# Kernel optimization log

Measured on AMD Instinct MI355X. Metric: run time of the kernel, lower is better.

Reference implementation:

```python
import jax, jax.numpy as jnp
from jax import lax

D_MODEL = 1024
BATCH = 32
SEQ = 256
DEPTH = 2
DEC_BATCH = 8
DEC_SEQ = 2048
PAST_LEN = 512

GRID_W = 64
CHUNK = 128
Q_BLOCK = 128
A_WIDTH = D_MODEL // 2
A_GROUPS = 4
A_GC = A_WIDTH // A_GROUPS
HEAD_DIM = 64
N_Q = (D_MODEL // 2) // HEAD_DIM
N_KV = N_Q // 4
GQA = N_Q // N_KV
Q_W = N_Q * HEAD_DIM
KV_W = N_KV * HEAD_DIM
ROPE_THETA = 10000.0
C_HEAD = 64
C_WIDTH = D_MODEL // 2
C_HEADS = C_WIDTH // C_HEAD
DECAY_LORA = 64
AAA_LORA = 64
GATE_LORA = 128
N_DIR = 2
RWKV_FEAT = 3 * C_WIDTH + DECAY_LORA + AAA_LORA
GN_EPS = 64e-5
N_BRANCH = 3
D_FF = 4 * D_MODEL
ALPHA = (2 * DEPTH) ** 0.25
BETA = (8 * DEPTH) ** -0.25
IN_SIZES = (A_WIDTH, A_WIDTH, Q_W, KV_W, KV_W, 3 * C_WIDTH, N_DIR * (DECAY_LORA + AAA_LORA), GATE_LORA, N_BRANCH * D_MODEL)
IN_COLS = A_WIDTH * 2 + Q_W + 2 * KV_W + 3 * C_WIDTH + N_DIR * (DECAY_LORA + AAA_LORA) + GATE_LORA + N_BRANCH * D_MODEL


def _split_cols(x, sizes):
    out, start = [], 0
    for s in sizes:
        out.append(x[..., start:start + s])
        start += s
    return out


def _layer_norm(x, g, b, eps=1e-5):
    xf = x.astype(jnp.float32)
    mu = jnp.mean(xf, -1, keepdims=True)
    var = jnp.mean(jnp.square(xf - mu), -1, keepdims=True)
    return ((xf - mu) * lax.rsqrt(var + eps)).astype(x.dtype) * g + b


def _rms_norm(x, g, eps=1e-6):
    xf = x.astype(jnp.float32)
    return (xf * lax.rsqrt(jnp.mean(xf * xf, -1, keepdims=True) + eps)).astype(x.dtype) * g


def _axial_rope(x):
    L = x.shape[1]
    rows = L // GRID_W
    row = jnp.repeat(jnp.arange(rows, dtype=jnp.float32), GRID_W)
    col = jnp.tile(jnp.arange(GRID_W, dtype=jnp.float32), rows)
    half = HEAD_DIM // 2
    inv_freq = ROPE_THETA ** (-jnp.arange(0, half, 2, dtype=jnp.float32) / half)
    xf = x.astype(jnp.float32)

    def rot(xp, pos):
        ang = pos[:, None] * inv_freq[None, :]
        cos = jnp.cos(ang)[None, :, None, :]
        sin = jnp.sin(ang)[None, :, None, :]
        x1, x2 = xp[..., :half // 2], xp[..., half // 2:]
        return jnp.concatenate([x1 * cos - x2 * sin, x2 * cos + x1 * sin], -1)

    out = jnp.concatenate([rot(xf[..., :half], row), rot(xf[..., half:], col)], -1)
    return out.astype(x.dtype)


def _blocked_attention(q, k, v):
    B, Lq = q.shape[0], q.shape[1]
    nb = Lq // Q_BLOCK
    qb = jnp.moveaxis(q.reshape(B, nb, Q_BLOCK, N_KV, GQA, HEAD_DIM), 1, 0)
    scale = HEAD_DIM ** -0.5

    def one_block(qblk):
        s = jnp.einsum('bqhgd,bkhd->bhgqk', qblk, k).astype(jnp.float32) * scale
        p = jax.nn.softmax(s, axis=-1).astype(v.dtype)
        return jnp.einsum('bhgqk,bkhd->bqhgd', p, v)

    o = lax.map(one_block, qb)
    return jnp.moveaxis(o, 0, 1).reshape(B, Lq, Q_W)


def _chunk_spatial_gate(u, v, ln_g, ln_b, w_s, b_s):
    B, L, _ = u.shape
    vn = _layer_norm(v, ln_g, ln_b).reshape(B, L // CHUNK, CHUNK, A_GROUPS, A_GC)
    s = jnp.einsum('gpq,bnqgc->bnpgc', w_s, vn) + b_s.T[None, None, :, :, None]
    return u * s.reshape(B, L, A_WIDTH)


def _token_shift(f, mu, reverse):
    zero = jnp.zeros_like(f[:, :1])
    nb = jnp.concatenate([f[:, 1:], zero], 1) if reverse else jnp.concatenate([zero, f[:, :-1]], 1)
    return f + mu * (nb - f)


def _wkv_scan(r, w, k, v, a, b, s0, reverse):
    xs = tuple(jnp.moveaxis(t.astype(jnp.float32), 1, 0) for t in (r, w, k, v, a, b))

    def step(S, xt):
        r_t, w_t, k_t, v_t, a_t, b_t = xt
        sa = jnp.einsum('bhvk,bhk->bhv', S, a_t)
        S = S * w_t[:, :, None, :] + sa[..., None] * b_t[:, :, None, :] + v_t[..., None] * k_t[:, :, None, :]
        return S, jnp.einsum('bhvk,bhk->bhv', S, r_t)

    s_fin, ys = lax.scan(step, s0.astype(jnp.float32), xs, reverse=reverse)
    return jnp.moveaxis(ys, 0, 1).astype(r.dtype), s_fin


def _rwkv_mix(rkv, lora, g_down, s0, P, l):
    B, L, _ = rkv.shape
    hs = lambda t: t.reshape(B, L, C_HEADS, C_HEAD)
    k_k = P['rwkv_k_k'][l].reshape(C_HEADS, C_HEAD)
    k_a = P['rwkv_k_a'][l].reshape(C_HEADS, C_HEAD)
    y_sum, bonus_sum, finals = 0.0, 0.0, []
    for d in range(N_DIR):
        f = _token_shift(jnp.concatenate([rkv, lora[:, :, d]], -1), P['rwkv_mu'][l, d], reverse=(d == 1))
        r, k, v, wd, ad = _split_cols(f, (C_WIDTH, C_WIDTH, C_WIDTH, DECAY_LORA, AAA_LORA))
        w_log = (-jax.nn.softplus(-(P['rwkv_w0'][l, d] + jnp.tanh(wd) @ P['rwkv_w2'][l, d])) - 0.5).astype(jnp.float32)
        decay = hs(jnp.exp(-jnp.exp(w_log)))
        a = hs(jax.nn.sigmoid(P['rwkv_a0'][l, d] + ad @ P['rwkv_a2'][l, d]))
        r, k, v = hs(r), hs(k), hs(v)
        kk = k * k_k
        kk = kk / jnp.maximum(jnp.sqrt(jnp.sum(jnp.square(kk.astype(jnp.float32)), -1, keepdims=True)), 1e-12).astype(kk.dtype)
        k_mod = k * (1 + (a - 1) * k_a)
        y, s_fin = _wkv_scan(r, decay, k_mod, v, -kk, kk * a, s0[:, d], reverse=(d == 1))
        y_sum = y_sum + y
        bonus_sum = bonus_sum + jnp.sum(r * k_mod * P['rwkv_r_k'][l], -1, keepdims=True) * v
        finals.append(s_fin)
    yf = y_sum.astype(jnp.float32)
    mu = jnp.mean(yf, -1, keepdims=True)
    var = jnp.mean(jnp.square(yf - mu), -1, keepdims=True)
    gn = ((yf - mu) * lax.rsqrt(var + GN_EPS)).astype(rkv.dtype).reshape(B, L, C_WIDTH)
    gn = gn * P['rwkv_lnx_g'][l] + P['rwkv_lnx_b'][l]
    g = jax.nn.sigmoid(g_down) @ P['rwkv_g2'][l]
    out = (gn + bonus_sum.reshape(B, L, C_WIDTH)) * g
    return out, jnp.stack(finals, axis=1)


def _trunk_layer(x, cvec, P, l, ctx):
    B, L, _ = x.shape
    latent = ctx is not None
    mod = (jax.nn.silu(cvec) @ P['w_ada'][l] + P['b_ada'][l])[:, None, :]
    sh1, sc1, g1, sh2, sc2, g2 = jnp.split(mod, 6, axis=-1)
    h = x * (1 + sc1) + sh1
    proj = h @ P['w_in'][l]
    uA, vA, q, k, v, rkv, lora, g_down, g_log = _split_cols(proj, IN_SIZES)
    oA = _chunk_spatial_gate(uA, vA, P['sgu_ln_g'][l], P['sgu_ln_b'][l], P['sgu_w'][l], P['sgu_b'][l])
    q = _rms_norm(q.reshape(B, L, N_Q, HEAD_DIM), P['q_norm'][l])
    k = _rms_norm(k.reshape(B, L, N_KV, HEAD_DIM), P['k_norm'][l])
    v = v.reshape(B, L, N_KV, HEAD_DIM)
    if latent:
        ctx_k, ctx_v, ctx_s = ctx
        q_r, k_r = _axial_rope(q), _axial_rope(k)
        oB = _blocked_attention(q_r, jnp.concatenate([ctx_k, k_r], 1), jnp.concatenate([ctx_v, v], 1))
        s0 = ctx_s
    else:
        oB = _blocked_attention(q, k, v)
        s0 = jnp.zeros((B, N_DIR, C_HEADS, C_HEAD, C_HEAD), jnp.float32)
    oC, s_fin = _rwkv_mix(rkv, lora.reshape(B, L, N_DIR, DECAY_LORA + AAA_LORA), g_down, s0, P, l)
    branches = jnp.stack([oA, oB, oC], axis=2)
    p = jnp.einsum('bljc,jcd->bljd', branches, P['w_branch'][l])
    gates = jax.nn.sigmoid(g_log.reshape(B, L, N_BRANCH, D_MODEL))
    mixed = jnp.sum(gates * p, axis=2) @ P['w_out'][l]
    x = _layer_norm(ALPHA * x + g1 * mixed, P['ln1_g'][l], P['ln1_b'][l])
    h = x * (1 + sc2) + sh2
    f = jnp.square(jax.nn.relu(h @ P['w_up'][l])) @ P['w_down'][l]
    x = _layer_norm(ALPHA * x + g2 * f, P['ln2_g'][l], P['ln2_b'][l])
    if latent:
        return x
    return x, (k, v, s_fin.astype(x.dtype))


def setup_inputs(seed: int = 0) -> dict:
    key = jax.random.key(seed)
    ks = iter(jax.random.split(key, 48))
    nrm = lambda shape, s=1.0: s * jax.random.normal(next(ks), shape, jnp.float32)
    return {
        'x_prompt': nrm((BATCH, SEQ, D_MODEL)),
        'x_sample': nrm((DEC_BATCH, DEC_SEQ, D_MODEL)),
        'cache_k': nrm((DEC_BATCH, DEPTH, PAST_LEN, N_KV, HEAD_DIM)),
        'cache_v': nrm((DEC_BATCH, DEPTH, PAST_LEN, N_KV, HEAD_DIM)),
        'state_wkv': nrm((DEC_BATCH, DEPTH, N_DIR, C_HEADS, C_HEAD, C_HEAD), 0.5),
        'c': nrm((DEC_BATCH, D_MODEL)),
        'c_ctx': nrm((D_MODEL,)),
        'w_ada': nrm((DEPTH, D_MODEL, 6 * D_MODEL), 0.5 * D_MODEL ** -0.5),
        'b_ada': nrm((DEPTH, 6 * D_MODEL), 0.01),
        'w_in': nrm((DEPTH, D_MODEL, IN_COLS), D_MODEL ** -0.5),
        'sgu_ln_g': 1.0 + nrm((DEPTH, A_WIDTH), 0.02),
        'sgu_ln_b': nrm((DEPTH, A_WIDTH), 0.02),
        'sgu_w': nrm((DEPTH, A_GROUPS, CHUNK, CHUNK), 0.5 * CHUNK ** -0.5),
        'sgu_b': 1.0 + nrm((DEPTH, A_GROUPS, CHUNK), 0.02),
        'q_norm': 1.0 + nrm((DEPTH, HEAD_DIM), 0.02),
        'k_norm': 1.0 + nrm((DEPTH, HEAD_DIM), 0.02),
        'rwkv_mu': jax.random.uniform(next(ks), (DEPTH, N_DIR, RWKV_FEAT), jnp.float32),
        'rwkv_w0': nrm((DEPTH, N_DIR, C_WIDTH), 0.5),
        'rwkv_w2': nrm((DEPTH, N_DIR, DECAY_LORA, C_WIDTH), 0.3 * DECAY_LORA ** -0.5),
        'rwkv_a0': nrm((DEPTH, N_DIR, C_WIDTH), 0.1),
        'rwkv_a2': nrm((DEPTH, N_DIR, AAA_LORA, C_WIDTH), 0.5 * AAA_LORA ** -0.5),
        'rwkv_k_k': 0.85 + nrm((DEPTH, C_WIDTH), 0.02),
        'rwkv_k_a': 1.0 + nrm((DEPTH, C_WIDTH), 0.02),
        'rwkv_r_k': nrm((DEPTH, C_HEADS, C_HEAD), 0.1),
        'rwkv_g2': nrm((DEPTH, GATE_LORA, C_WIDTH), GATE_LORA ** -0.5),
        'rwkv_lnx_g': 1.0 + nrm((DEPTH, C_WIDTH), 0.02),
        'rwkv_lnx_b': nrm((DEPTH, C_WIDTH), 0.02),
        'w_branch': nrm((DEPTH, N_BRANCH, C_WIDTH, D_MODEL), BETA * C_WIDTH ** -0.5),
        'w_out': nrm((DEPTH, D_MODEL, D_MODEL), BETA * D_MODEL ** -0.5),
        'ln1_g': 1.0 + nrm((DEPTH, D_MODEL), 0.02),
        'ln1_b': nrm((DEPTH, D_MODEL), 0.02),
        'w_up': nrm((DEPTH, D_MODEL, D_FF), D_MODEL ** -0.5),
        'w_down': nrm((DEPTH, D_FF, D_MODEL), BETA * D_FF ** -0.5),
        'ln2_g': 1.0 + nrm((DEPTH, D_MODEL), 0.02),
        'ln2_b': nrm((DEPTH, D_MODEL), 0.02),
    }


def reference(x_prompt, x_sample, cache_k, cache_v, state_wkv, c, c_ctx, w_ada, b_ada, w_in, sgu_ln_g, sgu_ln_b, sgu_w, sgu_b, q_norm, k_norm, rwkv_mu, rwkv_w0, rwkv_w2, rwkv_a0, rwkv_a2, rwkv_k_k, rwkv_k_a, rwkv_r_k, rwkv_g2, rwkv_lnx_g, rwkv_lnx_b, w_branch, w_out, ln1_g, ln1_b, w_up, w_down, ln2_g, ln2_b):
    P = dict(w_ada=w_ada, b_ada=b_ada, w_in=w_in, sgu_ln_g=sgu_ln_g, sgu_ln_b=sgu_ln_b, sgu_w=sgu_w, sgu_b=sgu_b,
             q_norm=q_norm, k_norm=k_norm, rwkv_mu=rwkv_mu, rwkv_w0=rwkv_w0, rwkv_w2=rwkv_w2, rwkv_a0=rwkv_a0,
# ... rest of the reference not shown
```

## Files before the change

### kernel.hip

```cpp
#include <hip/hip_runtime.h>
#include <hip/hip_cooperative_groups.h>
#include <cstdio>
namespace cg = cooperative_groups;

typedef unsigned short u16;
typedef __attribute__((ext_vector_type(8))) short bf16x8;
typedef __attribute__((ext_vector_type(4))) short bf16x4;
typedef __attribute__((ext_vector_type(4))) float f32x4;

#define DEV __device__ __forceinline__

constexpr int TCTX = 8192, TLAT = 16384, TT = 24576;
constexpr float ALPHA = 1.41421356237309515f;
constexpr float GN_EPS = 64e-5f;
constexpr int NTHR = 256;

constexpr size_t OFF_MOD = 0;
constexpr size_t OFF_COEF = 524288;
constexpr size_t OFF_CTR = 516096;
constexpr size_t OFF_W = 2101248;
constexpr size_t W_UP = 0, W_DOWN = 4194304, W_IN = 8388608, W_BR = 15335424, W_OUT = 16908288,
                 W_SGU = 17956864, W_W2 = 18022400, W_A2 = 18087936, W_G2 = 18153472, W_TOTAL = 18219008;
constexpr size_t OFF_KC = OFF_W + W_TOTAL * 2;
constexpr size_t KC_LAT = 1048576;
// ... 623 lines not shown
      *(bf16x8*)(Vs + r * 72 + cc) = rv[i];
    }
    __syncthreads();
    if (kt + 1 < nt) {
      const int key0 = (kt + 1) * 64;
#pragma unroll
      for (int i = 0; i < 2; ++i) {
        int c = tid + i * 256, r = c >> 3, cc = (c & 7) * 8;
        rk[i] = *(const bf16x8*)(Kc + (size_t)(key0 + r) * 64 + cc);
        rv[i] = *(const bf16x8*)(VTc + (size_t)r * LK + key0 + cc);
      }
    }
    f32x4 s[4][2];
#pragma unroll
    for (int nk = 0; nk < 4; ++nk)
#pragma unroll
      for (int qt = 0; qt < 2; ++qt) s[nk][qt] = (f32x4){0.f, 0.f, 0.f, 0.f};
#pragma unroll
    for (int ks = 0; ks < 2; ++ks)
#pragma unroll
      for (int nk = 0; nk < 4; ++nk) {
        bf16x8 a = *(const bf16x8*)(Ks + (nk * 16 + l15) * 72 + ks * 32 + quad * 8);
#pragma unroll
        for (int qt = 0; qt < 2; ++qt) s[nk][qt] = mfma16(a, qf[qt][ks], s[nk][qt]);
      }
#pragma unroll
    for (int qt = 0; qt < 2; ++qt) {
      float mx = -1e30f;
#pragma unroll
      for (int nk = 0; nk < 4; ++nk)
#pragma unroll
        for (int j = 0; j < 4; ++j) mx = fmaxf(mx, s[nk][qt][j]);
      mx = fmaxf(mx, shx(mx, 16, lane)); mx = fmaxf(mx, shx(mx, 32, lane));
      const float mnew = fmaxf(mrow[qt], mx);
      const float alpha = __builtin_amdgcn_exp2f((mrow[qt] - mnew) * C);
      mrow[qt] = mnew;
      lrow[qt] *= alpha;
#pragma unroll
      for (int dt = 0; dt < 4; ++dt) { o[dt][qt][0] *= alpha; o[dt][qt][1] *= alpha; o[dt][qt][2] *= alpha; o[dt][qt][3] *= alpha; }
      const float nmc = -mrow[qt] * C;
      float ls = 0.f;
#pragma unroll
      for (int nk = 0; nk < 4; ++nk)
#pragma unroll
        for (int j = 0; j < 4; ++j) { float pv = __builtin_amdgcn_exp2f(__builtin_fmaf(s[nk][qt][j], C, nmc)); ls += pv; s[nk][qt][j] = pv; }
      lrow[qt] += ls;
    }
#pragma unroll
    for (int ks = 0; ks < 2; ++ks) {
      bf16x8 pf[2];
#pragma unroll
      for (int qt = 0; qt < 2; ++qt) {
#pragma unroll
        for (int j = 0; j < 4; ++j) { pf[qt][j] = (short)f2bf(s[2 * ks][qt][j]); pf[qt][4 + j] = (short)f2bf(s[2 * ks + 1][qt][j]); }
      }
#pragma unroll
      for (int dt = 0; dt < 4; ++dt) {
        const u16* vr = Vs + (dt * 16 + l15) * 72 + quad * 4;
        bf16x4 v0 = *(const bf16x4*)(vr + (2 * ks) * 16), v1 = *(const bf16x4*)(vr + (2 * ks + 1) * 16);
        bf16x8 a;
        a[0] = v0[0]; a[1] = v0[1]; a[2] = v0[2]; a[3] = v0[3]; a[4] = v1[0]; a[5] = v1[1]; a[6] = v1[2]; a[7] = v1[3];
#pragma unroll
        for (int qt = 0; qt < 2; ++qt) o[dt][qt] = mfma16(a, pf[qt], o[dt][qt]);
      }
    }
  }
#pragma unroll
  for (int qt = 0; qt < 2; ++qt) {
    float lsum = lrow[qt];
    lsum += shx(lsum, 16, lane); lsum += shx(lsum, 32, lane);
    const float inv = frcp(lsum);
#pragma unroll
    for (int dt = 0; dt < 4; ++dt) {
      bf16x4 ov;
#pragma unroll
      for (int j = 0; j < 4; ++j) ov[j] = (short)f2bf(o[dt][qt][j] * inv);
      *(bf16x4*)(P + F_Q + (tq0 + qt * 16 + l15) * 512 + hq * 64 + dt * 16 + quad * 4) = ov;
    }
  }
}

DEV void sgu_item(PPtr p, int l, int item, unsigned char* smem) {
  u16* VnT = (u16*)smem;
  float* stats = (float*)(smem + 128 * 136 * 2);
  u16* P = (u16*)(p->ws + OFF_P);
  const u16* Wsb = (const u16*)(p->ws + OFF_W) + W_SGU;
  const int tid = tid_(), lane = tid & 63, wave = tid >> 6, l15 = lane & 15, quad = lane >> 4;
  const int wr = wave >> 1, wc = wave & 1;
  const size_t t0 = (size_t)item * 128;
  __syncthreads();
  {
    const int tok = tid >> 1, half = tid & 1;
    const u16* vr = P + F_VA + (t0 + tok) * 512 + half * 256;
    float sum = 0.f, sq = 0.f;
    for (int i = 0; i < 32; ++i) {
      float f[8]; unpack8(*(const bf16x8*)(vr + i * 8), f);
#pragma unroll
      for (int e = 0; e < 8; ++e) { sum += f[e]; sq += f[e] * f[e]; }
    }
    sum += dpp_xor1(sum); sq += dpp_xor1(sq);
    const float mu = sum * (1.f / 512.f);
    const float var = fmaxf(sq * (1.f / 512.f) - mu * mu, 0.f);
    if (half == 0) { stats[tok * 2] = mu; stats[tok * 2 + 1] = rsqrtf(var + 1e-5f); }
  }
  __syncthreads();
  for (int g = 0; g < 4; ++g) {
    {
      const int q = tid & 127, hf = tid >> 7;
      const float mu = stats[q * 2], rs = stats[q * 2 + 1];
      const u16* vr = P + F_VA + (t0 + q) * 512 + g * 128 + hf * 64;
      const float* lg = p->sgu_ln_g + l * 512 + g * 128 + hf * 64;
      const float* lb = p->sgu_ln_b + l * 512 + g * 128 + hf * 64;
      for (int i = 0; i < 8; ++i) {
        float f[8]; unpack8(*(const bf16x8*)(vr + i * 8), f);
#pragma unroll
        for (int e = 0; e < 8; ++e) VnT[(hf * 64 + i * 8 + e) * 136 + q] = f2bf((f[e] - mu) * rs * lg[i * 8 + e] + lb[i * 8 + e]);
      }
    }
    __syncthreads();
    f32x4 acc[4][4]; zero_acc<4>(acc);
#pragma unroll
    for (int ks = 0; ks < 4; ++ks) {
      bf16x8 a[4], bb[4];
#pragma unroll
      for (int m = 0; m < 4; ++m) a[m] = *(const bf16x8*)(Wsb + (size_t)g * 16384 + (wr * 64 + m * 16 + l15) * 128 + ks * 32 + quad * 8);
#pragma unroll
      for (int n = 0; n < 4; ++n) bb[n] = *(const bf16x8*)(VnT + (wc * 64 + n * 16 + l15) * 136 + ks * 32 + quad * 8);
#pragma unroll
      for (int m = 0; m < 4; ++m)
#pragma unroll
        for (int n = 0; n < 4; ++n) acc[m][n] = mfma16(a[m], bb[n], acc[m][n]);
    }
    const float* bias = p->sgu_b + l * 512 + g * 128;
    u16* ua = P + F_UA + t0 * 512 + g * 128;
    {
      u16* Cs = (u16*)(smem + 128 * 136 * 2 + 1024);
      epi_foreach<4>(acc, [&](int r, int c, float v) { Cs[r * 136 + c] = f2bf(v + bias[r]); });
      __syncthreads();
#pragma unroll 2
      for (int i = 0; i < 8; ++i) {
        const int c = tid + i * 256, row = c >> 4, cc = (c & 15) * 8;
        u16* e = ua + (size_t)row * 512 + cc;
        float fu[8], fs[8];
        unpack8(*(const bf16x8*)e, fu); unpack8(*(const bf16x8*)(Cs + row * 136 + cc), fs);
#pragma unroll
        for (int k = 0; k < 8; ++k) fu[k] *= fs[k];
        *(bf16x8*)e = pack8(fu);
      }
    }
    __syncthreads();
  }
}

template <int RS>
DEV void scan_item(PPtr p, int l, int item, bool lat, unsigned char* smem) {
  float* sR = (float*)smem;
  float* sK = sR + 2048; float* sV = sK + 2048; float* sW = sV + 2048; float* sA = sW + 2048; float* sB = sA + 2048;
  float* sY = sB + 2048;
  u16* XW = (u16*)(sY + 2048);
  u16* XA = XW + 32 * 72;
  const u16* P = (const u16*)(p->ws + OFF_P);
  const u16* Wb = (const u16*)(p->ws + OFF_W);
  u16* Y = (u16*)(p->ws + OFF_Y);
  float* COEF = (float*)(p->ws + OFF_COEF);
  const int tid = tid_(), lane = tid & 63, wave = tid >> 6, l15 = lane & 15, quad = lane >> 4;
  constexpr int LPR = 4 * RS, KPL = 16 / RS, ROWS = 64 / RS, NV4 = KPL / 4, KP2 = KPL / 2;
  if (lat) __builtin_amdgcn_s_setprio(3);
  const int rpart = item % RS, sci = item / RS;
  const int b = sci >> 4, h = (sci >> 1) & 7, d = sci & 1;
  const int L = lat ? 2048 : 256;
  const size_t tbase = lat ? TCTX + (size_t)b * 2048 : (size_t)b * 256;
  const int v = rpart * ROWS + tid / LPR, kq = tid % LPR, key0 = kq * KPL;
  f32x2 S2[KP2];
  if (lat) {
    const float* s0 = p->state_wkv + ((((size_t)(b * 2 + l) * 2 + d) * 8 + h) * 64 + v) * 64 + key0;
#pragma unroll
    for (int i = 0; i < NV4; ++i) { float4 t4 = *(const float4*)(s0 + i * 4); S2[2 * i] = (f32x2){t4.x, t4.y}; S2[2 * i + 1] = (f32x2){t4.z, t4.w}; }
  } else {
#pragma unroll
    for (int i = 0; i < KP2; ++i) S2[i] = (f32x2){0.f, 0.f};
  }
  const float* mu = p->rwkv_mu + (size_t)(l * 2 + d) * 1664;
  const int sl = tid >> 3, part = tid & 7, ch0 = part * 8;
  float* sC = (float*)(XA + 32 * 72);
  __syncthreads();
  if (tid < 64) {
    sC[tid] = mu[h * 64 + tid]; sC[64 + tid] = mu[512 + h * 64 + tid]; sC[128 + tid] = mu[1024 + h * 64 + tid];
    sC[192 + tid] = mu[1536 + tid]; sC[256 + tid] = mu[1600 + tid];
    sC[320 + tid] = p->rwkv_k_k[l * 512 + h * 64 + tid]; sC[384 + tid] = p->rwkv_k_a[l * 512 + h * 64 + tid]; sC[448 + tid] = p->rwkv_r_k[l * 512 + h * 64 + tid];
  }
  __syncthreads();
  const int lm = wave & 1, ln0 = (wave >> 1) * 2;
  const u16* w2T = Wb + W_W2 + (size_t)d * 512 * 64 + (size_t)(h * 64) * 64;
  const u16* a2T = Wb + W_A2 + (size_t)d * 512 * 64 + (size_t)(h * 64) * 64;
  const float* w0 = p->rwkv_w0 + (size_t)(l * 2 + d) * 512 + h * 64;
  const float* a0 = p->rwkv_a0 + (size_t)(l * 2 + d) * 512 + h * 64;
  const int nch = L >> 5;
  bf16x8 q_r, q_k, q_v, q_w, q_a, n_r, n_k, n_v, n_w, n_a;
#define SCAN_FETCH(cc)                                                                                   \
  {                                                                                                      \
    const int s_ = (cc) * 32 + sl;                                                                       \
    const size_t t_ = tbase + (d ? (L - 1 - s_) : s_);                                                   \
    const size_t tn_ = (s_ > 0) ? (d ? t_ + 1 : t_ - 1) : t_;                                            \
    q_r = *(const bf16x8*)(P + F_RKV + t_ * 1536 + h * 64 + ch0);                                        \
    q_k = *(const bf16x8*)(P + F_RKV + t_ * 1536 + 512 + h * 64 + ch0);                                  \
    q_v = *(const bf16x8*)(P + F_RKV + t_ * 1536 + 1024 + h * 64 + ch0);                                 \
    q_w = *(const bf16x8*)(P + F_LORA + t_ * 256 + d * 128 + ch0);                                       \
    q_a = *(const bf16x8*)(P + F_LORA + t_ * 256 + d * 128 + 64 + ch0);                                  \
    n_r = *(const bf16x8*)(P + F_RKV + tn_ * 1536 + h * 64 + ch0);                                       \
    n_k = *(const bf16x8*)(P + F_RKV + tn_ * 1536 + 512 + h * 64 + ch0);                                 \
    n_v = *(const bf16x8*)(P + F_RKV + tn_ * 1536 + 1024 + h * 64 + ch0);                                \
    n_w = *(const bf16x8*)(P + F_LORA + tn_ * 256 + d * 128 + ch0);                                      \
    n_a = *(const bf16x8*)(P + F_LORA + tn_ * 256 + d * 128 + 64 + ch0);                                 \
  }
  SCAN_FETCH(0)
  bf16x8 bwf[2][2], baf[2][2];
#pragma unroll
  for (int ks = 0; ks < 2; ++ks)
#pragma unroll
    for (int n = 0; n < 2; ++n) {
      bwf[ks][n] = *(const bf16x8*)(w2T + (size_t)((ln0 + n) * 16 + l15) * 64 + ks * 32 + quad * 8);
      baf[ks][n] = *(const bf16x8*)(a2T + (size_t)((ln0 + n) * 16 + l15) * 64 + ks * 32 + quad * 8);
    }
  for (int c = 0; c < nch; ++c) {
    const int s = c * 32 + sl;
    const int pos = d ? (L - 1 - s) : s;
    const size_t t = tbase + pos;
    const bool hasnb = s > 0;
    float fr[8], fk[8], fv[8], fw[8], fa[8];
    {
      unpack8(q_r, fr); unpack8(q_k, fk); unpack8(q_v, fv); unpack8(q_w, fw); unpack8(q_a, fa);
      float nr[8], nk[8], nv[8], nw[8], na[8];
      unpack8(n_r, nr); unpack8(n_k, nk); unpack8(n_v, nv); unpack8(n_w, nw); unpack8(n_a, na);
      if (!hasnb) {
#pragma unroll
        for (int i = 0; i < 8; ++i) { nr[i] = 0.f; nk[i] = 0.f; nv[i] = 0.f; nw[i] = 0.f; na[i] = 0.f; }
      }
#pragma unroll
      for (int i = 0; i < 8; ++i) {
        fr[i] += sC[ch0 + i] * (nr[i] - fr[i]); fk[i] += sC[64 + ch0 + i] * (nk[i] - fk[i]); fv[i] += sC[128 + ch0 + i] * (nv[i] - fv[i]);
        fw[i] += sC[192 + ch0 + i] * (nw[i] - fw[i]); fa[i] += sC[256 + ch0 + i] * (na[i] - fa[i]);
      }
    }
    if (c + 1 < nch) SCAN_FETCH(c + 1)
    {
      float tw[8];
#pragma unroll
      for (int i = 0; i < 8; ++i) tw[i] = 1.f - 2.f * frcp(__expf(2.f * fw[i]) + 1.f);
      *(bf16x8*)(XW + sl * 72 + ch0) = pack8(tw);
      *(bf16x8*)(XA + sl * 72 + ch0) = pack8(fa);
#pragma unroll
      for (int i = 0; i < 8; ++i) { sR[sl * 64 + ch0 + i] = fr[i]; sV[sl * 64 + ch0 + i] = fv[i]; }
    }
    __syncthreads();
    {
      f32x4 aw[2], aa[2];
#pragma unroll
      for (int n = 0; n < 2; ++n) { aw[n] = (f32x4){0.f, 0.f, 0.f, 0.f}; aa[n] = (f32x4){0.f, 0.f, 0.f, 0.f}; }
#pragma unroll
      for (int ks = 0; ks < 2; ++ks) {
        bf16x8 xw = *(const bf16x8*)(XW + (lm * 16 + l15) * 72 + ks * 32 + quad * 8);
        bf16x8 xa = *(const bf16x8*)(XA + (lm * 16 + l15) * 72 + ks * 32 + quad * 8);
#pragma unroll
        for (int n = 0; n < 2; ++n) {
          aw[n] = mfma16(xw, bwf[ks][n], aw[n]);
          aa[n] = mfma16(xa, baf[ks][n], aa[n]);
        }
      }
#pragma unroll
      for (int n = 0; n < 2; ++n) {
        const int ch = (ln0 + n) * 16 + l15;
        const float w0c = w0[ch], a0c = a0[ch];
#pragma unroll
        for (int j = 0; j < 4; ++j) {
          const int row = lm * 16 + quad * 4 + j;
          const float z = w0c + aw[n][j];
          sW[row * 64 + ch] = __expf(-0.60653065971263342f * sigmoidf_(z));
          sA[row * 64 + ch] = sigmoidf_(a0c + aa[n][j]);
        }
      }
    }
    __syncthreads();
    {
      float av[8], kk[8], ssq = 0.f, cf = 0.f;
#pragma unroll
      for (int i = 0; i < 8; ++i) { av[i] = sA[sl * 64 + ch0 + i]; kk[i] = fk[i] * sC[320 + ch0 + i]; ssq += kk[i] * kk[i]; }
      ssq += dpp_xor1(ssq); ssq += dpp_xor2(ssq); ssq += dpp_hmirror(ssq);
      const float inv = rsqrtf(fmaxf(ssq, 1e-24f));
#pragma unroll
      for (int i = 0; i < 8; ++i) {
        const float kn = kk[i] * inv;
        const float km = fk[i] * (1.f + (av[i] - 1.f) * sC[384 + ch0 + i]);
        cf += fr[i] * km * sC[448 + ch0 + i];
        sK[sl * 64 + ch0 + i] = km;
        sA[sl * 64 + ch0 + i] = -kn;
        sB[sl * 64 + ch0 + i] = kn * av[i];
      }
      cf += dpp_xor1(cf); cf += dpp_xor2(cf); cf += dpp_hmirror(cf);
      if (part == 0 && rpart == 0) COEF[(t * 8 + h) * 2 + d] = cf;
    }
    __syncthreads();
    {
      f32x2 wA[KP2], kA[KP2], aA[KP2], bA[KP2], rA[KP2]; float vA;
      f32x2 wB[KP2], kB[KP2], aB[KP2], bB[KP2], rB[KP2]; float vB;
#define SCAN_LOAD(W_, K_, A_, B_, R_, V_, st_)                                                                              \
  {                                                                                                                       \
    _Pragma("unroll") for (int i = 0; i < NV4; ++i) {                                                                     \
      float4 t4;                                                                                                          \
      t4 = *(const float4*)(sW + (st_) * 64 + key0 + i * 4); W_[2 * i] = (f32x2){t4.x, t4.y}; W_[2 * i + 1] = (f32x2){t4.z, t4.w}; \
      t4 = *(const float4*)(sK + (st_) * 64 + key0 + i * 4); K_[2 * i] = (f32x2){t4.x, t4.y}; K_[2 * i + 1] = (f32x2){t4.z, t4.w}; \
      t4 = *(const float4*)(sA + (st_) * 64 + key0 + i * 4); A_[2 * i] = (f32x2){t4.x, t4.y}; A_[2 * i + 1] = (f32x2){t4.z, t4.w}; \
      t4 = *(const float4*)(sB + (st_) * 64 + key0 + i * 4); B_[2 * i] = (f32x2){t4.x, t4.y}; B_[2 * i + 1] = (f32x2){t4.z, t4.w}; \
      t4 = *(const float4*)(sR + (st_) * 64 + key0 + i * 4); R_[2 * i] = (f32x2){t4.x, t4.y}; R_[2 * i + 1] = (f32x2){t4.z, t4.w}; \
    }                                                                                                                     \
    V_ = sV[(st_) * 64 + v];                                                                                              \
  }
#define SCAN_STEP(W_, K_, A_, B_, R_, V_, st_)                                                                              \
  {                                                                                                                       \
    f32x2 sacc = S2[0] * A_[0];                                                                                           \
    _Pragma("unroll") for (int i = 1; i < KP2; ++i) sacc = __builtin_elementwise_fma(S2[i], A_[i], sacc);                 \
    const f32x2 vv = {V_, V_};                                                                                            \
    f32x2 vk[KP2];                                                                                                        \
    _Pragma("unroll") for (int i = 0; i < KP2; ++i) vk[i] = vv * K_[i];                                                   \
    float sa = sacc.x + sacc.y;                                                                                           \
    sa += dpp_xor1(sa); sa += dpp_xor2(sa);                                                                               \
    if (LPR >= 8) sa += dpp_hmirror(sa);                                                                                  \
    if (LPR >= 16) sa += dpp_mirror(sa);                                                                                  \
    const f32x2 sav = {sa, sa};                                                                                           \
    f32x2 yacc = {0.f, 0.f};                                                                                              \
    _Pragma("unroll") for (int i = 0; i < KP2; ++i) {                                                                     \
      const f32x2 t = __builtin_elementwise_fma(sav, B_[i], vk[i]);                                                       \
      S2[i] = __builtin_elementwise_fma(S2[i], W_[i], t);                                                                 \
      yacc = __builtin_elementwise_fma(S2[i], R_[i], yacc);                                                               \
    }                                                                                                                     \
    float y = yacc.x + yacc.y;                                                                                            \
    y += dpp_xor1(y); y += dpp_xor2(y);                                                                                   \
    if (LPR >= 8) y += dpp_hmirror(y);                                                                                    \
    if (LPR >= 16) y += dpp_mirror(y);                                                                                    \
    sY[(st_) * 64 + v] = y;                                                                                               \
  }
      SCAN_LOAD(wA, kA, aA, bA, rA, vA, 0)
#pragma unroll 1
      for (int st = 0; st < 32; st += 2) {
        SCAN_LOAD(wB, kB, aB, bB, rB, vB, st + 1)
        SCAN_STEP(wA, kA, aA, bA, rA, vA, st)
        if (st + 2 < 32) SCAN_LOAD(wA, kA, aA, bA, rA, vA, st + 2)
        SCAN_STEP(wB, kB, aB, bB, rB, vB, st + 1)
      }
#undef SCAN_LOAD
#undef SCAN_STEP
    }
    __syncthreads();
    {
      float yv[8];
#pragma unroll
      for (int i = 0; i < 8; ++i) yv[i] = sY[sl * 64 + ch0 + i];
      if (ch0 >= rpart * ROWS && ch0 < (rpart + 1) * ROWS) *(bf16x8*)(Y + (size_t)d * TT * 512 + t * 512 + h * 64 + ch0) = pack8(yv);
    }
#undef SCAN_FETCH_DUMMY
  }
  __builtin_amdgcn_s_setprio(0);
  if (!lat) {
    float* dst = p->out + O_NST + ((((size_t)(b * 2 + l) * 2 + d) * 8 + h) * 64 + v) * 64 + key0;
#pragma unroll
    for (int i = 0; i < NV4; ++i) *(float4*)(dst + i * 4) = make_float4(S2[2 * i].x, S2[2 * i].y, S2[2 * i + 1].x, S2[2 * i + 1].y);
  }
  __syncthreads();
}

constexpr int SCAN_RS = 2;
constexpr int MIX_LS = 128 * SCAN_RS, MIX_CS = 512 * SCAN_RS, MIX_LA = 1024, MIX_SG = 192, MIX_CA = 512;
constexpr int MIX_B = MIX_LA + MIX_CS + MIX_SG + MIX_CA;
constexpr size_t OFF_CUTAB = 458752;

DEV void phase_mix(PPtr p, int l, unsigned char* smem) {
  unsigned* ctrA = (unsigned*)(p->ws + OFF_CTR) + l * 2;
  unsigned* ctrB = ctrA + 1;
  int* slot = (int*)(smem + SMEM_BYTES - 16);
  const int tidm = tid_();
  __syncthreads();
  if (tidm == 0) {
    const unsigned hw = __builtin_amdgcn_s_getreg((31 << 11) | 4), xcc = __builtin_amdgcn_s_getreg((3 << 11) | 20);
    const unsigned key = ((xcc & 15u) << 8) | ((hw >> 8) & 255u);
    slot[1] = (int)atomicAdd((unsigned*)(p->ws + OFF_CUTAB) + l * 4096 + key, 1u);
  }
  __syncthreads();
  const bool primary = slot[1] == 0;
  bool a_open = true, b_open = true;
  for (;;) {
    __syncthreads();
    if (tidm == 0) {
      int it = -1;
      if (primary) {
        if (a_open) { it = (int)atomicAdd(ctrA, 1u); if (it >= MIX_LS) { a_open = false; it = -1; } }
        if (it < 0 && b_open) { it = (int)atomicAdd(ctrB, 1u); if (it >= MIX_B) { b_open = false; it = -1; } else it += MIX_LS; }
      } else {
        if (b_open) { it = (int)atomicAdd(ctrB, 1u); if (it >= MIX_B) { b_open = false; it = -1; } else it += MIX_LS; }
        if (it < 0 && a_open) { it = (int)atomicAdd(ctrA, 1u); if (it >= MIX_LS) { a_open = false; it = -1; } }
      }
      *slot = it;
    }
    __syncthreads();
    int item = *slot;
    if (item < 0) break;
    if (item < MIX_LS) scan_item<SCAN_RS>(p, l, item, true, smem);
    else if ((item -= MIX_LS) < MIX_LA) attn_item(p, item, true, smem);
    else if ((item -= MIX_LA) < MIX_CS) scan_item<SCAN_RS>(p, l, item, false, smem);
    else if ((item -= MIX_CS) < MIX_SG) sgu_item(p, l, item, smem);
    else attn_item(p, item - MIX_SG, false, smem);
  }
}

DEV void phase_fin(PPtr p, int l, unsigned char* smem) {
  u16* As = (u16*)smem; u16* Bs = As + 128 * 72; u16* Zs = Bs + 128 * 72;
  const u16* P = (const u16*)(p->ws + OFF_P);
  const u16* W = (const u16*)(p->ws + OFF_W);
  u16* Y = (u16*)(p->ws + OFF_Y);
  const float* COEF = (const float*)(p->ws + OFF_COEF);
  const int tid = tid_();
  for (int id = vblock(); id < 384 * 4; id += gridDim.x) {
    int mt, nt; tile_map(id, 4, mt, nt);
    const int m0 = mt * 64, c0 = nt * 128;
    __syncthreads();
    for (int it = 0; it < 4; ++it) {
      const int slot = it * 256 + tid, pair = slot >> 3, sub = slot & 7;
      const int tok = pair >> 1, hd = pair & 1;
      const int ch = c0 + hd * 64 + sub * 8, head = nt * 2 + hd;
      const size_t t = (size_t)m0 + tok;
      const bool lat = t >= TCTX;
      const int pos = lat ? (int)((t - TCTX) & 2047) : (int)(t & 255);
      const int L = lat ? 2048 : 256;
      float y0[8], y1[8];
      unpack8(*(const bf16x8*)(Y + t * 512 + ch), y0);
      unpack8(*(const bf16x8*)(Y + (size_t)TT * 512 + t * 512 + ch), y1);
      float sum = 0.f;
#pragma unroll
      for (int i = 0; i < 8; ++i) { y0[i] += y1[i]; sum += y0[i]; }
      sum += dpp_xor1(sum); sum += dpp_xor2(sum); sum += dpp_hmirror(sum);
      const float mu = sum * (1.f / 64.f);
      float sq = 0.f;
#pragma unroll
      for (int i = 0; i < 8; ++i) { y0[i] -= mu; sq += y0[i] * y0[i]; }
      sq += dpp_xor1(sq); sq += dpp_xor2(sq); sq += dpp_hmirror(sq);
      const float rs = rsqrtf(sq * (1.f / 64.f) + GN_EPS);
      float vv[8], n0v[8], n1v[8];
      unpack8(*(const bf16x8*)(P + F_RKV + t * 1536 + 1024 + ch), vv);
      if (pos > 0) unpack8(*(const bf16x8*)(P + F_RKV + (t - 1) * 1536 + 1024 + ch), n0v);
      else {
#pragma unroll
        for (int i = 0; i < 8; ++i) n0v[i] = 0.f;
      }
      if (pos < L - 1) unpack8(*(const bf16x8*)(P + F_RKV + (t + 1) * 1536 + 1024 + ch), n1v);
      else {
#pragma unroll
        for (int i = 0; i < 8; ++i) n1v[i] = 0.f;
      }
      const float cf0 = COEF[(t * 8 + head) * 2], cf1 = COEF[(t * 8 + head) * 2 + 1];
      const float* mu0 = p->rwkv_mu + (size_t)(l * 2) * 1664 + 1024 + ch;
      const float* mu1 = p->rwkv_mu + (size_t)(l * 2 + 1) * 1664 + 1024 + ch;
      const float* lg = p->rwkv_lnx_g + l * 512 + ch;
      const float* lb = p->rwkv_lnx_b + l * 512 + ch;
      float z[8];
#pragma unroll
      for (int i = 0; i < 8; ++i) {
        const float vs0 = vv[i] + mu0[i] * (n0v[i] - vv[i]);
        const float vs1 = vv[i] + mu1[i] * (n1v[i] - vv[i]);
        z[i] = y0[i] * rs * lg[i] + lb[i] + cf0 * vs0 + cf1 * vs1;
      }
      *(bf16x8*)(Zs + tok * 136 + hd * 64 + sub * 8) = pack8(z);
    }
    ASig al{P + F_GD + (size_t)m0 * 128, 128};
    f32x4 acc[2][4]; zero_acc<2>(acc);
    gemm_mainloop<2>(acc, al, W + W_G2 + (size_t)c0 * 128, 128, 128, As, Bs);
    u16* dst = Y + (size_t)m0 * 512 + c0;
    epi_bf16<2>(acc, As, dst, 512, [&](int r, int c, float v) { return v * bf2f(Zs[r * 136 + c]); });
    {
      const float* xr0 = (l == 0) ? (m0 < TCTX ? p->x_prompt + (size_t)m0 * 1024 : p->x_sample + (size_t)(m0 - TCTX) * 1024) : p->out + (size_t)m0 * 1024;
      const float* mod = (const float*)(p->ws + OFF_MOD) + (size_t)(l * 9 + cv_of(m0)) * 6144;
      u16* Pw = (u16*)(p->ws + OFF_P);
#pragma unroll 4
      for (int i = 0; i < 8; ++i) {
        const int c = tid + i * 256, row = c >> 5, cc = c & 31;
        const int hcol = (cc < 16) ? c0 + cc * 8 : 512 + c0 + (cc - 16) * 8;
        bf16x8 hv;
        if (l == 0) { AModX al{xr0, mod + 1024, mod}; hv = al(row, hcol); }
        else {
          const float2 ms = *(const float2*)((const float*)(p->ws + OFF_ST) + (size_t)TT * 2 + ((size_t)m0 + row) * 2);
          const float* xr = xr0 + (size_t)row * 1024 + hcol;
          const float* lg = p->ln2_g + hcol; const float* lb = p->ln2_b + hcol;
          float f[8];
#pragma unroll
          for (int e = 0; e < 8; ++e) {
            const float xv = (xr[e] - ms.x) * ms.y * lg[e] + lb[e];
            f[e] = xv * (1.f + mod[1024 + hcol + e]) + mod[hcol + e];
          }
          hv = pack8(f);
        }
        u16* d = (cc < 16) ? Pw + F_VA + ((size_t)m0 + row) * 512 + c0 + cc * 8 : Y + (size_t)TT * 512 + ((size_t)m0 + row) * 512 + c0 + (cc - 16) * 8;
        *(bf16x8*)d = hv;
      }
    }
  }
}

DEV void phase_merge1(PPtr p, int l, unsigned char* smem) {
  u16* Ct = (u16*)(smem + 32768);
  u16* P = (u16*)(p->ws + OFF_P);
  const u16* W = (const u16*)(p->ws + OFF_W);
  const u16* Y = (const u16*)(p->ws + OFF_Y);
  const u16* HLO = P + F_VA;
  const u16* HHI = Y + (size_t)TT * 512;
  u16* MIX = P + F_RKV;
  TQ tq{(unsigned*)(p->ws + OFF_GQ) + (l * 5 + 1) * 128, 192 * 8, xcc_id(), 0};
  int* slot = (int*)(smem + SMEM_BYTES - 16);
  const int tidq = tid_();
  bool pre = false;
  int id = tq_pull(tq, slot, tidq);
  while (id >= 0) {
    int mt, nt; tile_map(id, 8, mt, nt);
    const int m0 = mt * 128, n0 = nt * 128;
    const int idn = tq_pull(tq, slot, tidq); const bool hn = idn >= 0;
    int mtn = 0, ntn = 0; if (hn) tile_map(idn, 8, mtn, ntn);
    f32x4 mix[4][4]; zero_acc<4>(mix);
#pragma unroll 1
    for (int j = 0; j < 3; ++j) {
      const u16* br = ((j == 0) ? P + F_UA : (j == 1) ? P + F_Q : Y) + (size_t)m0 * 512;
      const u16* wb = W + W_BR + ((size_t)j * 1024 + n0) * 512;
      unsigned sg[4][4][2];
      {
        f32x4 accG[4][4]; zero_acc<4>(accG);
        const u16* wg = W + W_IN + ((size_t)3712 + j * 1024 + n0) * 1024;
        gemm_mainloop_dma<4>(accG, HLO + (size_t)m0 * 512, 512, wg, 1024, 512, smem, pre || j > 0, HHI + (size_t)m0 * 512, 512, wg + 512, 1024);
        gemm_mainloop_dma<4>(accG, HHI + (size_t)m0 * 512, 512, wg + 512, 1024, 512, smem, true, br, 512, wb, 512);
#pragma unroll
        for (int m = 0; m < 4; ++m)
#pragma unroll
          for (int n = 0; n < 4; ++n) {
            sg[m][n][0] = pk2(sigmoidf_(accG[m][n][0]), sigmoidf_(accG[m][n][1]));
            sg[m][n][1] = pk2(sigmoidf_(accG[m][n][2]), sigmoidf_(accG[m][n][3]));
          }
      }
      const u16* nA; const u16* nB;
      if (j < 2) { nA = HLO + (size_t)m0 * 512; nB = W + W_IN + ((size_t)3712 + (j + 1) * 1024 + n0) * 1024; }
      else { nA = hn ? HLO + (size_t)mtn * 128 * 512 : nullptr; nB = W + W_IN + ((size_t)3712 + ntn * 128) * 1024; }
      f32x4 accP[4][4]; zero_acc<4>(accP);
      gemm_mainloop_dma<4, false>(accP, br, 512, wb, 512, 512, smem, true, nA, 512, nB, 1024);
#pragma unroll
      for (int m = 0; m < 4; ++m)
#pragma unroll
        for (int n = 0; n < 4; ++n) {
          mix[m][n][0] += __uint_as_float(sg[m][n][0] << 16) * accP[m][n][0];
          mix[m][n][1] += __uint_as_float(sg[m][n][0] & 0xffff0000u) * accP[m][n][1];
          mix[m][n][2] += __uint_as_float(sg[m][n][1] << 16) * accP[m][n][2];
          mix[m][n][3] += __uint_as_float(sg[m][n][1] & 0xffff0000u) * accP[m][n][3];
        }
    }
    pre = hn;
    u16* dst = MIX + (size_t)m0 * 1024 + n0;
    epi_bf16<4>(mix, Ct, dst, 1024, [](int, int, float v) { return v; });
    id = idn;
  }
}

DEV void phase_merge2(PPtr p, int l, unsigned char* smem) {
  const u16* P = (const u16*)(p->ws + OFF_P);
  const u16* W = (const u16*)(p->ws + OFF_W);
  const float* MOD = (const float*)(p->ws + OFF_MOD);
  const u16* MIX = P + F_RKV;
  TQ tq{(unsigned*)(p->ws + OFF_GQ) + (l * 5 + 2) * 128, 192 * 8, xcc_id(), 0};
  int* slot = (int*)(smem + SMEM_BYTES - 16);
  const int tidq = tid_();
  bool pre = false;
  int id = tq_pull(tq, slot, tidq);
  while (id >= 0) {
    int mt, nt; tile_map(id, 8, mt, nt);
    const int m0 = mt * 128, n0 = nt * 128;
    const int idn = tq_pull(tq, slot, tidq); const bool hn = idn >= 0;
    int mtn = 0, ntn = 0; if (hn) tile_map(idn, 8, mtn, ntn);
    const float* xrow0 = (l == 0) ? (m0 < TCTX ? p->x_prompt + (size_t)m0 * 1024 : p->x_sample + (size_t)(m0 - TCTX) * 1024) : p->out + (size_t)m0 * 1024;
    const float* g1 = MOD + (size_t)(l * 9 + cv_of(m0)) * 6144 + 2048 + n0;
    f32x4 acc[4][4]; zero_acc<4>(acc);
    gemm_mainloop_dma<4>(acc, MIX + (size_t)m0 * 1024, 1024, W + W_OUT + (size_t)n0 * 1024, 1024, 1024, smem, pre,
                         hn ? MIX + (size_t)mtn * 128 * 1024 : nullptr, 1024, W + W_OUT + (size_t)ntn * 128 * 1024, 1024);
    pre = hn;
    float* dst = p->out + (size_t)m0 * 1024 + n0;
    const float* xs = xrow0 + n0;
    const float* st2 = (const float*)(p->ws + OFF_ST) + (size_t)TT * 2 + (size_t)m0 * 2;
    const float* lng = p->ln2_g + n0; const float* lnb = p->ln2_b + n0;
    epi_f32(acc, (float*)(smem + 32768), [&](int r, int c, float4 a) {
      float4 x4 = *(const float4*)(xs + (size_t)r * 1024 + c);
      const float4 g4 = *(const float4*)(g1 + c);
      if (l == 1) {
        const float2 ms = *(const float2*)(st2 + r * 2);
        const float4 lg = *(const float4*)(lng + c), lb = *(const float4*)(lnb + c);
        x4 = make_float4((x4.x - ms.x) * ms.y * lg.x + lb.x, (x4.y - ms.x) * ms.y * lg.y + lb.y, (x4.z - ms.x) * ms.y * lg.z + lb.z, (x4.w - ms.x) * ms.y * lg.w + lb.w);
      }
      *(float4*)(dst + (size_t)r * 1024 + c) = make_float4(ALPHA * x4.x + g4.x * a.x, ALPHA * x4.y + g4.y * a.y, ALPHA * x4.z + g4.z * a.z, ALPHA * x4.w + g4.w * a.w);
    });
    id = idn;
  }
}

DEV void phase_ln(PPtr p, const float* g, const float* bta, const float* modl, int sc_off, int sh_off, float* stats) {
  const int tid = tid_(); const int lane = tid & 63, wave = tid >> 6;
  float4 nv[4];
  {
    const float* r0 = p->out + (size_t)(blockIdx.x * 4 + wave) * 1024;
#pragma unroll
    for (int i = 0; i < 4; ++i) nv[i] = *(const float4*)(r0 + (i * 64 + lane) * 4);
  }
  for (int u = blockIdx.x; u < TT / 4; u += gridDim.x) {
    float* row = p->out + (size_t)(u * 4 + wave) * 1024;
    float4 v[4];
    float sum = 0.f;
#pragma unroll
    for (int i = 0; i < 4; ++i) { v[i] = nv[i]; sum += v[i].x + v[i].y + v[i].z + v[i].w; }
    if (u + (int)gridDim.x < TT / 4) {
      const float* rn = row + (size_t)gridDim.x * 4 * 1024;
#pragma unroll
      for (int i = 0; i < 4; ++i) nv[i] = *(const float4*)(rn + (i * 64 + lane) * 4);
    }
    sum = wave_sum(sum, lane);
    const float mu = sum * (1.f / 1024.f);
    float sq = 0.f;
#pragma unroll
    for (int i = 0; i < 4; ++i) {
      v[i].x -= mu; v[i].y -= mu; v[i].z -= mu; v[i].w -= mu;
      sq += v[i].x * v[i].x + v[i].y * v[i].y + v[i].z * v[i].z + v[i].w * v[i].w;
    }
    sq = wave_sum(sq, lane);
    const float rs = rsqrtf(sq * (1.f / 1024.f) + 1e-5f);
    if (stats && lane == 0) *(float2*)(stats + (size_t)(u * 4 + wave) * 2) = make_float2(mu, rs);
#pragma unroll
    for (int i = 0; i < 4; ++i) {
      const int c = (i * 64 + lane) * 4;
      float4 gg = *(const float4*)(g + c), bb = *(const float4*)(bta + c);
      float4 o4 = make_float4(v[i].x * rs * gg.x + bb.x, v[i].y * rs * gg.y + bb.y, v[i].z * rs * gg.z + bb.z, v[i].w * rs * gg.w + bb.w);
      if (!stats) *(float4*)(row + c) = o4;
      if (modl) {
        const float* mrow = modl + (size_t)cv_of(u * 4 + wave) * 6144;
        const float4 s4 = *(const float4*)(mrow + sc_off + c), h4 = *(const float4*)(mrow + sh_off + c);
        uint2 hv;
        hv.x = pk2(o4.x * (1.f + s4.x) + h4.x, o4.y * (1.f + s4.y) + h4.y);
        hv.y = pk2(o4.z * (1.f + s4.z) + h4.z, o4.w * (1.f + s4.w) + h4.w);
        *(uint2*)((u16*)(p->ws + OFF_H) + (size_t)(u * 4 + wave) * 1024 + c) = hv;
      }
    }
  }
}

DEV void phase_ffn1(PPtr p, int l, unsigned char* smem) {
  u16* Ct = (u16*)(smem + 32768);
  const u16* W = (const u16*)(p->ws + OFF_W);
  const u16* H = (const u16*)(p->ws + OFF_H);
  u16* HID = (u16*)(p->ws + OFF_HID);
  TQ tq{(unsigned*)(p->ws + OFF_GQ) + (l * 5 + 3) * 128, 192 * 32, xcc_id(), 0};
  int* slot = (int*)(smem + SMEM_BYTES - 16);
  const int tidq = tid_();
  bool pre = false;
  int id = tq_pull(tq, slot, tidq);
  while (id >= 0) {
    int mt, nt; tile_map(id, 32, mt, nt);
    const int m0 = mt * 128, n0 = nt * 128;
    const int idn = tq_pull(tq, slot, tidq); const bool hn = idn >= 0;
    int mtn = 0, ntn = 0; if (hn) tile_map(idn, 32, mtn, ntn);
    f32x4 acc[4][4]; zero_acc<4>(acc);
    gemm_mainloop_dma<4>(acc, H + (size_t)m0 * 1024, 1024, W + W_UP + (size_t)n0 * 1024, 1024, 1024, smem, pre,
                         hn ? H + (size_t)mtn * 128 * 1024 : nullptr, 1024, W + W_UP + (size_t)ntn * 128 * 1024, 1024);
    pre = hn;
    u16* dst = HID + (size_t)m0 * 4096 + n0;
    epi_bf16<4>(acc, Ct, dst, 4096, [](int, int, float v) { float q = fmaxf(v, 0.f); return q * q; });
    id = idn;
  }
}

DEV void phase_ffn2(PPtr p, int l, unsigned char* smem) {
  const u16* W = (const u16*)(p->ws + OFF_W);
  const float* MOD = (const float*)(p->ws + OFF_MOD);
  const u16* HID = (const u16*)(p->ws + OFF_HID);
  TQ tq{(unsigned*)(p->ws + OFF_GQ) + (l * 5 + 4) * 128, 192 * 8, xcc_id(), 0};
  int* slot = (int*)(smem + SMEM_BYTES - 16);
  const int tidq = tid_();
  bool pre = false;
  int id = tq_pull(tq, slot, tidq);
  while (id >= 0) {
    int mt, nt; tile_map(id, 8, mt, nt);
    const int m0 = mt * 128, n0 = nt * 128;
    const int idn = tq_pull(tq, slot, tidq); const bool hn = idn >= 0;
    int mtn = 0, ntn = 0; if (hn) tile_map(idn, 8, mtn, ntn);
    const float* g2 = MOD + (size_t)(l * 9 + cv_of(m0)) * 6144 + 5120 + n0;
    f32x4 acc[4][4]; zero_acc<4>(acc);
    gemm_mainloop_dma<4>(acc, HID + (size_t)m0 * 4096, 4096, W + W_DOWN + (size_t)n0 * 4096, 4096, 4096, smem, pre,
                         hn ? HID + (size_t)mtn * 128 * 4096 : nullptr, 4096, W + W_DOWN + (size_t)ntn * 128 * 4096, 4096);
    pre = hn;
    float* dst = p->out + (size_t)m0 * 1024 + n0;
    const float* st1 = (const float*)(p->ws + OFF_ST) + (size_t)m0 * 2;
    const float* lng = p->ln1_g + l * 1024 + n0; const float* lnb = p->ln1_b + l * 1024 + n0;
    epi_f32(acc, (float*)(smem + 32768), [&](int r, int c, float4 a) {
      float* e = dst + (size_t)r * 1024 + c;
      const float2 ms = *(const float2*)(st1 + r * 2);
      const float4 y4 = *(const float4*)e, g4 = *(const float4*)(g2 + c), lg = *(const float4*)(lng + c), lb = *(const float4*)(lnb + c);
      const float4 x4 = make_float4((y4.x - ms.x) * ms.y * lg.x + lb.x, (y4.y - ms.x) * ms.y * lg.y + lb.y, (y4.z - ms.x) * ms.y * lg.z + lb.z, (y4.w - ms.x) * ms.y * lg.w + lb.w);
      *(float4*)e = make_float4(ALPHA * x4.x + g4.x * a.x, ALPHA * x4.y + g4.y * a.y, ALPHA * x4.z + g4.z * a.z, ALPHA * x4.w + g4.w * a.w);
    });
    id = idn;
  }
}

__global__ void __launch_bounds__(NTHR, 2) fwd_megakernel(Params p_unused) {
  __shared__ __attribute__((aligned(16))) unsigned char smem[SMEM_BYTES];
// ... 63 lines not shown
```

Baseline: 4.310 ms.

## Interleave scan operand loads per array and use single row split for context scans

Restructures the RWKV scan inner loop so each operand array for the next step is reloaded from shared memory right after its last use in the current step. This replaces the double-buffered A/B register sets, which should lower register pressure while still overlapping LDS loads with math. Context-token scans now use a row-split factor of 1 instead of 2, giving fewer but larger work items in the mixing phase. That cuts per-item overhead but reduces parallelism for context scans.

```diff
diff --git a/kernel.hip b/kernel.hip
--- a/kernel.hip
+++ b/kernel.hip
@@ -949,53 +949,48 @@
     __syncthreads();
     {
       f32x2 wA[KP2], kA[KP2], aA[KP2], bA[KP2], rA[KP2]; float vA;
-      f32x2 wB[KP2], kB[KP2], aB[KP2], bB[KP2], rB[KP2]; float vB;
-#define SCAN_LOAD(W_, K_, A_, B_, R_, V_, st_)                                                                              \
-  {                                                                                                                       \
-    _Pragma("unroll") for (int i = 0; i < NV4; ++i) {                                                                     \
-      float4 t4;                                                                                                          \
-      t4 = *(const float4*)(sW + (st_) * 64 + key0 + i * 4); W_[2 * i] = (f32x2){t4.x, t4.y}; W_[2 * i + 1] = (f32x2){t4.z, t4.w}; \
-      t4 = *(const float4*)(sK + (st_) * 64 + key0 + i * 4); K_[2 * i] = (f32x2){t4.x, t4.y}; K_[2 * i + 1] = (f32x2){t4.z, t4.w}; \
-      t4 = *(const float4*)(sA + (st_) * 64 + key0 + i * 4); A_[2 * i] = (f32x2){t4.x, t4.y}; A_[2 * i + 1] = (f32x2){t4.z, t4.w}; \
-      t4 = *(const float4*)(sB + (st_) * 64 + key0 + i * 4); B_[2 * i] = (f32x2){t4.x, t4.y}; B_[2 * i + 1] = (f32x2){t4.z, t4.w}; \
-      t4 = *(const float4*)(sR + (st_) * 64 + key0 + i * 4); R_[2 * i] = (f32x2){t4.x, t4.y}; R_[2 * i + 1] = (f32x2){t4.z, t4.w}; \
-    }                                                                                                                     \
-    V_ = sV[(st_) * 64 + v];                                                                                              \
-  }
-#define SCAN_STEP(W_, K_, A_, B_, R_, V_, st_)                                                                              \
-  {                                                                                                                       \
-    f32x2 sacc = S2[0] * A_[0];                                                                                           \
-    _Pragma("unroll") for (int i = 1; i < KP2; ++i) sacc = __builtin_elementwise_fma(S2[i], A_[i], sacc);                 \
-    const f32x2 vv = {V_, V_};                                                                                            \
-    f32x2 vk[KP2];                                                                                                        \
-    _Pragma("unroll") for (int i = 0; i < KP2; ++i) vk[i] = vv * K_[i];                                                   \
-    float sa = sacc.x + sacc.y;                                                                                           \
-    sa += dpp_xor1(sa); sa += dpp_xor2(sa);                                                                               \
-    if (LPR >= 8) sa += dpp_hmirror(sa);                                                                                  \
-    if (LPR >= 16) sa += dpp_mirror(sa);                                                                                  \
-    const f32x2 sav = {sa, sa};                                                                                           \
-    f32x2 yacc = {0.f, 0.f};                                                                                              \
-    _Pragma("unroll") for (int i = 0; i < KP2; ++i) {                                                                     \
-      const f32x2 t = __builtin_elementwise_fma(sav, B_[i], vk[i]);                                                       \
-      S2[i] = __builtin_elementwise_fma(S2[i], W_[i], t);                                                                 \
-      yacc = __builtin_elementwise_fma(S2[i], R_[i], yacc);                                                               \
-    }                                                                                                                     \
-    float y = yacc.x + yacc.y;                                                                                            \
-    y += dpp_xor1(y); y += dpp_xor2(y);                                                                                   \
-    if (LPR >= 8) y += dpp_hmirror(y);                                                                                    \
-    if (LPR >= 16) y += dpp_mirror(y);                                                                                    \
-    sY[(st_) * 64 + v] = y;                                                                                               \
-  }
-      SCAN_LOAD(wA, kA, aA, bA, rA, vA, 0)
-#pragma unroll 1
-      for (int st = 0; st < 32; st += 2) {
-        SCAN_LOAD(wB, kB, aB, bB, rB, vB, st + 1)
-        SCAN_STEP(wA, kA, aA, bA, rA, vA, st)
-        if (st + 2 < 32) SCAN_LOAD(wA, kA, aA, bA, rA, vA, st + 2)
-        SCAN_STEP(wB, kB, aB, bB, rB, vB, st + 1)
-      }
-#undef SCAN_LOAD
-#undef SCAN_STEP
+#define SCAN_LD(X_, arr_, st_)                                                                                   \
+  _Pragma("unroll") for (int i = 0; i < NV4; ++i) {                                                              \
+    const float4 t4 = *(const float4*)((arr_) + (st_) * 64 + key0 + i * 4);                                      \
+    X_[2 * i] = (f32x2){t4.x, t4.y}; X_[2 * i + 1] = (f32x2){t4.z, t4.w};                                        \
+  }
+      SCAN_LD(aA, sA, 0) SCAN_LD(kA, sK, 0) SCAN_LD(bA, sB, 0) SCAN_LD(wA, sW, 0) SCAN_LD(rA, sR, 0)
+      vA = sV[v];
+#pragma unroll 2
+      for (int st = 0; st < 32; ++st) {
+        const int sn = (st + 1) & 31;
+        f32x2 sacc = S2[0] * aA[0];
+#pragma unroll
+        for (int i = 1; i < KP2; ++i) sacc = __builtin_elementwise_fma(S2[i], aA[i], sacc);
+        SCAN_LD(aA, sA, sn)
+        const f32x2 vv = {vA, vA};
+        f32x2 vk[KP2];
+#pragma unroll
+        for (int i = 0; i < KP2; ++i) vk[i] = vv * kA[i];
+        SCAN_LD(kA, sK, sn)
+        vA = sV[sn * 64 + v];
+        float sa = sacc.x + sacc.y;
+        sa += dpp_xor1(sa); sa += dpp_xor2(sa);
+        if (LPR >= 8) sa += dpp_hmirror(sa);
+        if (LPR >= 16) sa += dpp_mirror(sa);
+        const f32x2 sav = {sa, sa};
+#pragma unroll
+        for (int i = 0; i < KP2; ++i) vk[i] = __builtin_elementwise_fma(sav, bA[i], vk[i]);
+        SCAN_LD(bA, sB, sn)
+#pragma unroll
+        for (int i = 0; i < KP2; ++i) S2[i] = __builtin_elementwise_fma(S2[i], wA[i], vk[i]);
+        SCAN_LD(wA, sW, sn)
+        f32x2 yacc = S2[0] * rA[0];
+#pragma unroll
+        for (int i = 1; i < KP2; ++i) yacc = __builtin_elementwise_fma(S2[i], rA[i], yacc);
+        SCAN_LD(rA, sR, sn)
+        float y = yacc.x + yacc.y;
+        y += dpp_xor1(y); y += dpp_xor2(y);
+        if (LPR >= 8) y += dpp_hmirror(y);
+        if (LPR >= 16) y += dpp_mirror(y);
+        sY[st * 64 + v] = y;
+      }
+#undef SCAN_LD
     }
     __syncthreads();
     {
@@ -1016,7 +1011,8 @@
 }
 
 constexpr int SCAN_RS = 2;
-constexpr int MIX_LS = 128 * SCAN_RS, MIX_CS = 512 * SCAN_RS, MIX_LA = 1024, MIX_SG = 192, MIX_CA = 512;
+constexpr int SCAN_RS_CTX = 1;
+constexpr int MIX_LS = 128 * SCAN_RS, MIX_CS = 512 * SCAN_RS_CTX, MIX_LA = 1024, MIX_SG = 192, MIX_CA = 512;
 constexpr int MIX_B = MIX_LA + MIX_CS + MIX_SG + MIX_CA;
 constexpr size_t OFF_CUTAB = 458752;
 
@@ -1052,7 +1048,7 @@
     if (item < 0) break;
     if (item < MIX_LS) scan_item<SCAN_RS>(p, l, item, true, smem);
     else if ((item -= MIX_LS) < MIX_LA) attn_item(p, item, true, smem);
-    else if ((item -= MIX_LA) < MIX_CS) scan_item<SCAN_RS>(p, l, item, false, smem);
+    else if ((item -= MIX_LA) < MIX_CS) scan_item<SCAN_RS_CTX>(p, l, item, false, smem);
     else if ((item -= MIX_CS) < MIX_SG) sgu_item(p, l, item, smem);
     else attn_item(p, item - MIX_SG, false, smem);
   }
```

New measurement: 4.147 ms. -3.8%, faster.
